# Kernel tuning notes

Hardware: AMD Instinct MI355X
Metric: run time of the kernel (lower is better)

## Reference

```python
"""One inference step of a hybrid decoder layer stack (Hymba-style parallel head groups).

Each layer: x + W_o [ GLA_heads(RMSNorm(x)) ; ConformerConv_groups(RMSNorm(x)) ]  (one combined input
projection whose columns are partitioned between the two mixers, one output projection), then
x + SwiGLU(RMSNorm(x)).  A final RMSNorm ends the trunk.

Inputs:
  x_prompt   (BATCH, SEQ, D_MODEL)         new sequences, positions 0..SEQ-1
  x_sample   (DEC_BATCH, DEC_SEQ, D_MODEL) new tokens at positions PAST_LEN..PAST_LEN+DEC_SEQ-1
  state_gla  (DEPTH, DEC_BATCH, N_HEADS_A, HEAD_K, HEAD_V)  GLA recurrent matrix state
  state_conv (DEPTH, DEC_BATCH, CONV_W-1, D_CONV)           last CONV_W-1 GLU outputs (depthwise conv input)
  weights (leading DEPTH axis except norm_final)
Outputs (tuple):
  y_prompt          (BATCH, SEQ, D_MODEL)
  y_sample          (DEC_BATCH, DEC_SEQ, D_MODEL)
  new_gla_prompt    (DEPTH, BATCH, N_HEADS_A, HEAD_K, HEAD_V)
  new_conv_prompt   (DEPTH, BATCH, CONV_W-1, D_CONV)
  new_gla_sample    (DEPTH, DEC_BATCH, N_HEADS_A, HEAD_K, HEAD_V)
  new_conv_sample   (DEPTH, DEC_BATCH, CONV_W-1, D_CONV)
"""
import jax, jax.numpy as jnp
from jax import lax
import numpy as np

D_MODEL = 2048
BATCH = 4
SEQ = 2048
DEPTH = 1
DEC_BATCH = 128
DEC_SEQ = 1

D_MIX = D_MODEL
D_A = D_MIX // 2
D_CONV = D_MIX - D_A
N_HEADS_A = 4
HEAD_V = D_A // N_HEADS_A
D_K = D_A // 2
HEAD_K = D_K // N_HEADS_A
GATE_RANK = 16
GATE_NORM = 16.0
CHUNK = 16
CONV_W = 31
D_FF = ((8 * D_MODEL // 3 + 255) // 256) * 256
IN_SIZES = (D_K, D_K, D_A, GATE_RANK, D_A, 2 * D_CONV)
IN_COLS = sum(IN_SIZES)
IN_SPLITS = tuple(int(s) for s in np.cumsum(IN_SIZES)[:-1])
RMS_EPS = 1e-6
LN_EPS = 1e-5


def rmsnorm(x, g):
    xf = x.astype(jnp.float32)
    y = xf * lax.rsqrt(jnp.mean(xf * xf, axis=-1, keepdims=True) + RMS_EPS)
    return (y * g.astype(jnp.float32)).astype(x.dtype)


def layernorm(x, g, b):
    xf = x.astype(jnp.float32)
    mu = jnp.mean(xf, axis=-1, keepdims=True)
    xc = xf - mu
    y = xc * lax.rsqrt(jnp.mean(xc * xc, axis=-1, keepdims=True) + LN_EPS)
    return (y * g.astype(jnp.float32) + b.astype(jnp.float32)).astype(x.dtype)


def gla_recurrence(q, k, v, log_a, s0):
    """Per-token gated linear attention S_t = diag(a_t) S_{t-1} + k_t^T v_t, o_t = q_t S_t,
    evaluated in chunks of CHUNK tokens (exact per-token causality inside each chunk).
    q,k,log_a: (B,T,H,DK); v: (B,T,H,DV); s0: (B,H,DK,DV). Returns o (B,T,H,DV) f32, S (B,H,DK,DV) f32."""
    B, T, H, DK = q.shape
    DV = v.shape[-1]
    n = -(-T // CHUNK)
    pad = n * CHUNK - T
    padf = lambda a: jnp.pad(a.astype(jnp.float32), ((0, 0), (0, pad), (0, 0), (0, 0)))
    to_chunks = lambda a: padf(a).reshape(B, n, CHUNK, H, a.shape[-1]).transpose(1, 0, 3, 2, 4)
    qc, kc, vc, gc = to_chunks(q), to_chunks(k), to_chunks(v), to_chunks(log_a)
    causal = jnp.tril(jnp.ones((CHUNK, CHUNK), dtype=bool))[:, :, None]

    def step(S, inp):
        qi, ki, vi, gi = inp
        b = jnp.cumsum(gi, axis=-2)
        diff = b[..., :, None, :] - b[..., None, :, :]
        decay = jnp.exp(jnp.where(causal, diff, -jnp.inf))
        A = jnp.einsum('bhid,bhjd,bhijd->bhij', qi, ki, decay)
        o = jnp.einsum('bhij,bhjv->bhiv', A, vi) + jnp.einsum('bhid,bhdv->bhiv', qi * jnp.exp(b), S)
        b_last = b[..., -1:, :]
        S = jnp.exp(b_last[..., 0, :])[..., None] * S + jnp.einsum(
            'bhjd,bhjv->bhdv', ki * jnp.exp(b_last - b), vi)
        return S, o

    S, o = lax.scan(step, s0.astype(jnp.float32), (qc, kc, vc, gc))
    o = o.transpose(1, 0, 3, 2, 4).reshape(B, n * CHUNK, H, DV)[:, :T]
    return o, S


def causal_depthwise_conv(u, buf, w, b):
    """u: (B,T,C) new rows; buf: (B,CONV_W-1,C) previous rows; w: (CONV_W,C); b: (C,)."""
    full = jnp.concatenate([buf.astype(u.dtype), u], axis=1)
    y = lax.conv_general_dilated(
        full, w.astype(u.dtype)[:, None, :], window_strides=(1,), padding='VALID',
        dimension_numbers=('NWC', 'WIO', 'NWC'), feature_group_count=u.shape[-1])
    return y + b.astype(u.dtype), full[:, -(CONV_W - 1):]


def hybrid_layer(x, s_gla, s_conv, norm_mix, w_in, w_gate_up, b_gate, gla_norm,
                 conv_w, conv_b, conv_ln_g, conv_ln_b, w_out, norm_ffn, w_ffn_in, w_ffn_out):
    B, T, _ = x.shape
    h = rmsnorm(x, norm_mix)
    z = h @ w_in
    q, k, v, g_lr, g_out, u = jnp.split(z, IN_SPLITS, axis=-1)
    q = q.reshape(B, T, N_HEADS_A, HEAD_K) * (HEAD_K ** -0.5)
    k = k.reshape(B, T, N_HEADS_A, HEAD_K)
    v = v.reshape(B, T, N_HEADS_A, HEAD_V)
    gate_logit = (g_lr @ w_gate_up + b_gate).astype(jnp.float32)
    log_a = (jax.nn.log_sigmoid(gate_logit) / GATE_NORM).reshape(B, T, N_HEADS_A, HEAD_K)
    o, S_new = gla_recurrence(q, k, v, log_a, s_gla)
    o = rmsnorm(o, gla_norm) * jax.nn.silu(g_out.reshape(B, T, N_HEADS_A, HEAD_V).astype(jnp.float32))
    o_a = o.reshape(B, T, D_A).astype(x.dtype)
    ua, ug = jnp.split(u, 2, axis=-1)
    glu = ua * jax.nn.sigmoid(ug)
    c, conv_buf_new = causal_depthwise_conv(glu, s_conv, conv_w, conv_b)
    c = jax.nn.silu(layernorm(c, conv_ln_g, conv_ln_b))
    x = x + jnp.concatenate([o_a, c], axis=-1) @ w_out
    hf = rmsnorm(x, norm_ffn) @ w_ffn_in
    f_gate, f_up = jnp.split(hf, 2, axis=-1)
    x = x + (jax.nn.silu(f_gate) * f_up) @ w_ffn_out
    return x, S_new.astype(x.dtype), conv_buf_new.astype(x.dtype)


def setup_inputs(seed: int = 0) -> dict:
    key = jax.random.key(seed)
    ks = jax.random.split(key, 20)
    nrm = lambda k, shape, s: jax.random.normal(k, shape, jnp.float32) * s
    return {
        "x_prompt": nrm(ks[0], (BATCH, SEQ, D_MODEL), 1.0),
        "x_sample": nrm(ks[1], (DEC_BATCH, DEC_SEQ, D_MODEL), 1.0),
        "state_gla": nrm(ks[2], (DEPTH, DEC_BATCH, N_HEADS_A, HEAD_K, HEAD_V), 0.5),
        "state_conv": nrm(ks[3], (DEPTH, DEC_BATCH, CONV_W - 1, D_CONV), 0.5),
        "norm_mix": 1.0 + nrm(ks[4], (DEPTH, D_MODEL), 0.02),
        "w_in": nrm(ks[5], (DEPTH, D_MODEL, IN_COLS), D_MODEL ** -0.5),
        "w_gate_up": nrm(ks[6], (DEPTH, GATE_RANK, D_K), GATE_RANK ** -0.5),
        "b_gate": nrm(ks[7], (DEPTH, D_K), 0.1),
        "gla_norm": 1.0 + nrm(ks[8], (DEPTH, HEAD_V), 0.02),
        "conv_w": nrm(ks[9], (DEPTH, CONV_W, D_CONV), CONV_W ** -0.5),
        "conv_b": nrm(ks[10], (DEPTH, D_CONV), 0.01),
        "conv_ln_g": 1.0 + nrm(ks[11], (DEPTH, D_CONV), 0.02),
        "conv_ln_b": nrm(ks[12], (DEPTH, D_CONV), 0.01),
        "w_out": nrm(ks[13], (DEPTH, D_MIX, D_MODEL), D_MIX ** -0.5),
        "norm_ffn": 1.0 + nrm(ks[14], (DEPTH, D_MODEL), 0.02),
        "w_ffn_in": nrm(ks[15], (DEPTH, D_MODEL, 2 * D_FF), D_MODEL ** -0.5),
        "w_ffn_out": nrm(ks[16], (DEPTH, D_FF, D_MODEL), D_FF ** -0.5),
        "norm_final": 1.0 + nrm(ks[17], (D_MODEL,), 0.02),
    }


def reference(x_prompt, x_sample, state_gla, state_conv, norm_mix, w_in, w_gate_up, b_gate,
              gla_norm, conv_w, conv_b, conv_ln_g, conv_ln_b, w_out, norm_ffn, w_ffn_in,
              w_ffn_out, norm_final):
    yp, ys = x_prompt, x_sample
    bp = x_prompt.shape[0]
    gla_p, conv_p, gla_s, conv_s = [], [], [], []
    for l in range(DEPTH):
        params = (norm_mix[l], w_in[l], w_gate_up[l], b_gate[l], gla_norm[l], conv_w[l], conv_b[l],
                  conv_ln_g[l], conv_ln_b[l], w_out[l], norm_ffn[l], w_ffn_in[l], w_ffn_out[l])
        s0 = jnp.zeros((bp, N_HEADS_A, HEAD_K, HEAD_V), jnp.float32)
        c0 = jnp.zeros((bp, CONV_W - 1, D_CONV), x_prompt.dtype)
        yp, sp, cp = hybrid_layer(yp, s0, c0, *params)
        ys, ss, cs = hybrid_layer(ys, state_gla[l], state_conv[l], *params)
        gla_p.append(sp)
        conv_p.append(cp)
        gla_s.append(ss)
        conv_s.append(cs)
    yp = rmsnorm(yp, norm_final)
    ys = rmsnorm(ys, norm_final)
    return (yp, ys, jnp.stack(gla_p), jnp.stack(conv_p), jnp.stack(gla_s), jnp.stack(conv_s))
```

## Files before the change

### kernel.hip

```cpp
#include <hip/hip_runtime.h>
#include <cstdio>
#include <cstdint>
constexpr int PG8_DUMMY = 0;
namespace pg8 {
#define PG8_LAS __attribute__((address_space(3)))
typedef unsigned short bf16_t;
typedef short bf16x8 __attribute__((ext_vector_type(8)));
typedef float f32x4 __attribute__((ext_vector_type(4)));
typedef unsigned u32x4 __attribute__((ext_vector_type(4)));
constexpr int BM = 256, BK = 64, HALF = 128, HTB = HALF * BK * 2  , STAGE_BYTES = 8 * HTB, NXCD = 8, WGM = 8;

__host__ __device__ __forceinline__ int lds_byte(int r, int c) { const int st = (r >> 4) * 2 + (c >> 5), rr = r & 15, cc = c & 31, ob = rr * 64 + cc * 2; return st * 1024 + (ob ^ (((ob >> 9) & 1) << 5)); }
__host__ __device__ __forceinline__ void stage_rc(int b, int& R, int& C) { const int st = b / 1024, sb = b % 1024, swz = sb ^ (((sb >> 9) & 1) << 5); R = (st >> 1) * 16 + swz / 64; C = (st & 1) * 32 + (swz % 64) / 2; }
__host__ __device__ __forceinline__ int perm32(int rho) { const int n = rho >> 4, i = rho & 15; return 8 * (i >> 2) + 4 * n + (i & 3); }

struct Unit { int pm, pn; };
struct Gemm { const bf16_t* A; const bf16_t* Bt; int M, N, K; };

struct StaticOrder {
    int nM, nN, nwg, G, c;
    __host__ __device__ void init(int M, int N, int G_, int c_) { nM = M / BM; nN = N / BM; nwg = nM * nN; G = G_; c = c_; }
    __host__ __device__ bool next(int i, Unit& u) const {
        const long L = (long)i * G + c; if (L >= nwg) return false;
        int wgid = (int)L; { const int q = nwg / NXCD, r = nwg % NXCD, xcd = wgid % NXCD, off = wgid / NXCD; wgid = (xcd < r ? xcd * (q + 1) : r * (q + 1) + (xcd - r) * q) + off; }
        const int nig = WGM * nN, gid = wgid / nig, fm = gid * WGM, gsz = (nM - fm) < WGM ? (nM - fm) : WGM;
        u.pm = fm + ((wgid % nig) % gsz); u.pn = (wgid % nig) / gsz; return true;
    }
    __device__ __forceinline__ void a_ready(const Unit&) const {}
    __device__ __forceinline__ void done(const Unit&) const {}
};
__device__ __forceinline__ unsigned cvt_pk_bf16(float lo, float hi) { unsigned r; asm volatile("v_cvt_pk_bf16_f32 %0, %1, %2" : "=v"(r) : "v"(lo), "v"(hi)); return r; }
typedef float f32x2 __attribute__((ext_vector_type(2)));
typedef unsigned u32x2v __attribute__((ext_vector_type(2)));
__device__ __forceinline__ float silu_f(float x) { return x * __builtin_amdgcn_rcpf(1.0f + __expf(-x)); }
struct EpiStoreBf16 {
    static constexpr bool PERM = true, AFTER_DRAIN = false;
    bf16_t* O; int ldc;
    __device__ __forceinline__ void operator()(const f32x4 (&acc)[2][2][4][2], const Unit& u, int wr, int wc, int fr, int fq) const {
        const int row0 = u.pm * BM + wr * 64 + fr, col0 = u.pn * BM + wc * 32 + 8 * fq;
#pragma unroll
        for (int ai = 0; ai < 2; ++ai)
#pragma unroll
            for (int m = 0; m < 4; ++m) { bf16_t* rowp = O + (size_t)(row0 + ai * HALF + m * 16) * ldc + col0;
#pragma unroll
                for (int bj = 0; bj < 2; ++bj) { const f32x4 v0 = acc[ai][bj][m][0], v1 = acc[ai][bj][m][1];
                    u32x4 w; w.x = cvt_pk_bf16(v0[0], v0[1]); w.y = cvt_pk_bf16(v0[2], v0[3]); w.z = cvt_pk_bf16(v1[0], v1[1]); w.w = cvt_pk_bf16(v1[2], v1[3]);
                    *(u32x4*)(rowp + bj * HALF) = w; } }
    }
};
struct EpiSwiglu {
    static constexpr bool PERM = true, AFTER_DRAIN = false;
    bf16_t* O; int ldc;
    __device__ __forceinline__ void operator()(const f32x4 (&acc)[2][2][4][2], const Unit& u, int wr, int wc, int fr, int fq) const {
        const int row0 = u.pm * BM + wr * 64 + fr, col0 = u.pn * HALF + wc * 32 + 8 * fq;
#pragma unroll
        for (int ai = 0; ai < 2; ++ai)
#pragma unroll
            for (int m = 0; m < 4; ++m) { bf16_t* rowp = O + (size_t)(row0 + ai * HALF + m * 16) * ldc + col0;
                float h[8];
#pragma unroll
                for (int n = 0; n < 2; ++n)
#pragma unroll
                    for (int e = 0; e < 4; ++e) h[4 * n + e] = silu_f(acc[ai][0][m][n][e]) * acc[ai][1][m][n][e];
                u32x4 w; w.x = cvt_pk_bf16(h[0], h[1]); w.y = cvt_pk_bf16(h[2], h[3]); w.z = cvt_pk_bf16(h[4], h[5]); w.w = cvt_pk_bf16(h[6], h[7]);
                *(u32x4*)rowp = w; }
    }
};
struct EpiResF32 {
    static constexpr bool PERM = false, AFTER_DRAIN = false;
    const float* base0; const float* base1; float* out; int ldc, msplit, mreal;
    __device__ __forceinline__ void operator()(const f32x4 (&acc)[2][2][4][2], const Unit& u, int wr, int wc, int fr, int fq) const {
        const int row0 = u.pm * BM + wr * 64 + fr, col0 = u.pn * BM + wc * 32 + 4 * fq;
#pragma unroll
        for (int ai = 0; ai < 2; ++ai)
#pragma unroll
            for (int m = 0; m < 4; ++m) { const int row = row0 + ai * HALF + m * 16;
                if (row < mreal) {
                    const float* bp = (row < msplit ? base0 + (size_t)row * ldc : base1 + (size_t)(row - msplit) * ldc) + col0; float* op = out + (size_t)row * ldc + col0;
                    f32x4 b[2][2];
#pragma unroll
                    for (int bj = 0; bj < 2; ++bj)
#pragma unroll
                        for (int n = 0; n < 2; ++n) b[bj][n] = *(const f32x4*)(bp + bj * HALF + n * 16);
#pragma unroll
                    for (int bj = 0; bj < 2; ++bj)
#pragma unroll
                        for (int n = 0; n < 2; ++n) *(f32x4*)(op + bj * HALF + n * 16) = b[bj][n] + acc[ai][bj][m][n];
                } }
    }
};
template <class Epi, class Sched, bool ALIGN_EPI = false, bool SP2 = false>
__device__ __forceinline__ void gemm_phase(PG8_LAS unsigned char* lds, const Gemm g, const Sched& S, const Epi& E) {
    const int tid = threadIdx.x, wid = __builtin_amdgcn_readfirstlane(tid >> 6), lane = tid & 63, wr = wid >> 2, wc = wid & 3, fr = lane & 15, fq = lane >> 4;
    const int K = g.K, nt = K / BK;
    unsigned voffA[2], voffB[2];
#pragma unroll
    for (int i = 0; i < 2; ++i) { int R, C; stage_rc(tid * 16 + i * 8192, R, C); const int Rb = Epi::PERM ? ((R & ~31) + perm32(R & 31)) : R;
        voffA[i] = (unsigned)(R * K + C) * 2u; voffB[i] = (unsigned)(Rb * K + C) * 2u; }
    const size_t kstep = (size_t)(BK * 2);
    const size_t hstep = (size_t)HALF * K * 2;
    const size_t tstep = 2 * hstep;
    const unsigned ldsw = (unsigned)wid * 1024u;
    const int aoff = lds_byte(wr * 64 + fr, fq * 8), boff = lds_byte(wc * 32 + fr, fq * 8);
#define PG8_SA(b, h) (((b) * 2 + (h)) * HTB)
#define PG8_SB(b, h) ((4 + (b) * 2 + (h)) * HTB)
#define PG8_STAGE(bufoff, gbase, voff) do { _Pragma("unroll") for (int _i = 0; _i < 2; ++_i) \
        __builtin_amdgcn_global_load_lds((const unsigned*)((const char*)(gbase) + (voff)[_i]), (PG8_LAS unsigned*)(lds + (bufoff) + ldsw + _i * 8192), 16, 0, 0); } while (0)
#define PG8_LDA(dst, b, h) do { _Pragma("unroll") for (int m = 0; m < 4; ++m) _Pragma("unroll") for (int k = 0; k < 2; ++k) dst[m][k] = *(const PG8_LAS bf16x8*)(lds + PG8_SA(b, h) + aoff + m * 2048 + k * 1024); } while (0)
#define PG8_LDB(dst, b, h) do { _Pragma("unroll") for (int n = 0; n < 2; ++n) _Pragma("unroll") for (int k = 0; k < 2; ++k) dst[n][k] = *(const PG8_LAS bf16x8*)(lds + PG8_SB(b, h) + boff + n * 2048 + k * 1024); } while (0)
#define PG8_MMA(ai, bj, At, Bt) do { __builtin_amdgcn_s_setprio(1); _Pragma("unroll") for (int m = 0; m < 4; ++m) _Pragma("unroll") for (int n = 0; n < 2; ++n) _Pragma("unroll") for (int k = 0; k < 2; ++k) \
        acc[ai][bj][m][n] = __builtin_amdgcn_mfma_f32_16x16x32_bf16(Bt[n][k], At[m][k], acc[ai][bj][m][n], 0, 0, 0); __builtin_amdgcn_s_setprio(0); } while (0)
#define PG8_WAIT_V(n) asm volatile("s_waitcnt vmcnt(" #n ")" ::: "memory")
#define PG8_WAIT_L(n) asm volatile("s_waitcnt lgkmcnt(" #n ")" ::: "memory")
#define PG8_BAR __builtin_amdgcn_s_barrier()
#define PG8_SCHED __builtin_amdgcn_sched_barrier(0)
    Unit cur, nxt; int ui = 0;
    if (!S.next(0, cur)) return;
    f32x4 acc[2][2][4][2];
#pragma unroll
    for (int a = 0; a < 2; ++a)
#pragma unroll
        for (int b = 0; b < 2; ++b)
#pragma unroll
            for (int m = 0; m < 4; ++m)
#pragma unroll
                for (int n = 0; n < 2; ++n) acc[a][b][m][n] = (f32x4){0.f, 0.f, 0.f, 0.f};
    bf16x8 At[4][2], B0[2][2], B1[2][2];
    const char* cA = (const char*)g.A + (size_t)cur.pm * tstep; const char* cB = (const char*)g.Bt + (size_t)cur.pn * tstep;
    S.a_ready(cur);
    if constexpr (SP2) {
        PG8_STAGE(PG8_SB(0, 0), cB, voffB); PG8_STAGE(PG8_SB(0, 1), cB + hstep, voffB); PG8_STAGE(PG8_SA(0, 0), cA, voffA); PG8_STAGE(PG8_SA(0, 1), cA + hstep, voffA);
        if (wr == 1) PG8_BAR;
        PG8_WAIT_V(2); PG8_BAR;
        PG8_STAGE(PG8_SB(1, 0), cB + kstep, voffB); PG8_STAGE(PG8_SA(1, 0), cA + kstep, voffA); PG8_STAGE(PG8_SB(1, 1), cB + hstep + kstep, voffB);
        PG8_WAIT_V(6); PG8_BAR;
    } else {
        PG8_STAGE(PG8_SB(0, 0), cB, voffB); PG8_STAGE(PG8_SA(0, 0), cA, voffA); PG8_STAGE(PG8_SB(0, 1), cB + hstep, voffB); PG8_STAGE(PG8_SA(0, 1), cA + hstep, voffA);
        if (wr == 1) PG8_BAR;
        PG8_WAIT_V(4); PG8_BAR;
        PG8_STAGE(PG8_SB(1, 0), cB + kstep, voffB); PG8_STAGE(PG8_SA(1, 0), cA + kstep, voffA); PG8_STAGE(PG8_SB(1, 1), cB + hstep + kstep, voffB);
        PG8_WAIT_V(6); PG8_BAR;
    }
    for (;;) {
        const bool has_next = S.next(ui + 1, nxt);
        const char* nA = has_next ? (const char*)g.A + (size_t)nxt.pm * tstep : cA; const char* nB = has_next ? (const char*)g.Bt + (size_t)nxt.pn * tstep : cB;
        for (int t = 0; t < nt; t += 2) {
            const bool last = (t == nt - 2);
            const char* a1 = cA + (size_t)(t + 1) * kstep;
            const char* a2 = last ? nA : cA + (size_t)(t + 2) * kstep; const char* b2 = last ? nB : cB + (size_t)(t + 2) * kstep;
            const char* a3 = a2 + kstep; const char* b3 = b2 + kstep;
            if (last && has_next) S.a_ready(nxt);
            if constexpr (SP2) {
            PG8_LDB(B0, 0, 0); PG8_LDB(B1, 0, 1); PG8_SCHED; PG8_LDA(At, 0, 0); PG8_STAGE(PG8_SA(1, 1), a1 + hstep, voffA);
            PG8_WAIT_V(8); PG8_WAIT_L(0); PG8_BAR; PG8_MMA(0, 0, At, B0); PG8_MMA(0, 1, At, B1); PG8_BAR; PG8_SCHED;
            PG8_LDA(At, 0, 1); PG8_STAGE(PG8_SB(0, 0), b2, voffB); PG8_STAGE(PG8_SB(0, 1), b2 + hstep, voffB); PG8_STAGE(PG8_SA(0, 0), a2, voffA);
            PG8_WAIT_V(8); PG8_WAIT_L(0); PG8_BAR; PG8_MMA(1, 0, At, B0); PG8_MMA(1, 1, At, B1); PG8_BAR; PG8_SCHED;
            PG8_LDB(B0, 1, 0); PG8_LDB(B1, 1, 1); PG8_SCHED; PG8_LDA(At, 1, 0); PG8_STAGE(PG8_SA(0, 1), a2 + hstep, voffA);
            PG8_WAIT_V(8); PG8_WAIT_L(0); PG8_BAR; PG8_MMA(0, 0, At, B0); PG8_MMA(0, 1, At, B1); PG8_BAR; PG8_SCHED;
            PG8_LDA(At, 1, 1); PG8_STAGE(PG8_SB(1, 0), b3, voffB); PG8_STAGE(PG8_SB(1, 1), b3 + hstep, voffB); PG8_STAGE(PG8_SA(1, 0), a3, voffA);
            PG8_WAIT_V(8); PG8_WAIT_L(0); PG8_BAR; PG8_MMA(1, 0, At, B0); PG8_MMA(1, 1, At, B1); PG8_BAR; PG8_SCHED;
            } else {
            PG8_LDB(B0, 0, 0); PG8_SCHED; PG8_LDA(At, 0, 0); PG8_STAGE(PG8_SA(1, 1), a1 + hstep, voffA);
            PG8_WAIT_L(8); PG8_BAR; PG8_WAIT_L(0); PG8_MMA(0, 0, At, B0); PG8_BAR; PG8_SCHED;
            PG8_LDB(B1, 0, 1); PG8_STAGE(PG8_SB(0, 0), b2, voffB);
            PG8_BAR; PG8_WAIT_L(0); PG8_MMA(0, 1, At, B1); PG8_BAR;
            PG8_LDA(At, 0, 1); PG8_STAGE(PG8_SA(0, 0), a2, voffA);
            PG8_BAR; PG8_WAIT_L(0); PG8_MMA(1, 0, At, B0); PG8_BAR; PG8_SCHED;
            PG8_STAGE(PG8_SB(0, 1), b2 + hstep, voffB);
            PG8_WAIT_V(6); PG8_BAR; PG8_MMA(1, 1, At, B1); PG8_BAR;
            PG8_LDB(B0, 1, 0); PG8_SCHED; PG8_LDA(At, 1, 0); PG8_STAGE(PG8_SA(0, 1), a2 + hstep, voffA);
            PG8_WAIT_L(8); PG8_BAR; PG8_WAIT_L(0); PG8_MMA(0, 0, At, B0); PG8_BAR; PG8_SCHED;
            PG8_LDB(B1, 1, 1); PG8_STAGE(PG8_SB(1, 0), b3, voffB);
            PG8_BAR; PG8_WAIT_L(0); PG8_MMA(0, 1, At, B1); PG8_BAR;
            PG8_LDA(At, 1, 1); PG8_STAGE(PG8_SA(1, 0), a3, voffA);
            PG8_BAR; PG8_WAIT_L(0); PG8_MMA(1, 0, At, B0); PG8_BAR; PG8_SCHED;
            PG8_STAGE(PG8_SB(1, 1), b3 + hstep, voffB);
            PG8_WAIT_V(6); PG8_BAR; PG8_MMA(1, 1, At, B1); PG8_BAR;
            }
        }
        if constexpr (ALIGN_EPI) { if (wr == 0) PG8_BAR; }
        if constexpr (!Epi::AFTER_DRAIN) { E(acc, cur, wr, wc, fr, fq); S.done(cur); }
        if (!has_next) break;
#pragma unroll
        for (int a = 0; a < 2; ++a)
#pragma unroll
            for (int b = 0; b < 2; ++b)
#pragma unroll
                for (int m = 0; m < 4; ++m)
#pragma unroll
                    for (int n = 0; n < 2; ++n) acc[a][b][m][n] = (f32x4){0.f, 0.f, 0.f, 0.f};
        cur = nxt; cA = nA; cB = nB; ++ui;
        if constexpr (ALIGN_EPI) { if (wr == 1) PG8_BAR; }
    }
    PG8_WAIT_V(0);
    if constexpr (!ALIGN_EPI) { if (wr == 0) PG8_BAR; }
    PG8_BAR;
    if constexpr (Epi::AFTER_DRAIN) { E.fused(acc, cur, wr, wc, fr, fq, lds, wid, lane); S.done(cur); }
#undef PG8_SA
#undef PG8_SB
#undef PG8_STAGE
#undef PG8_LDA
#undef PG8_LDB
#undef PG8_MMA
#undef PG8_WAIT_V
#undef PG8_WAIT_L
#undef PG8_BAR
#undef PG8_SCHED
}
}

constexpr int NWAVES = 8;
constexpr int DM = 2048, MP = 8192, MS = 128, MR = MP + MS  , MPAD = 8448  , SEQ = 2048, NB = 4;
constexpr int NH = 4, HK = 128, HV = 256, DK = 512, DA = 1024, DC_ = 1024, GR = 16, CW = 31, DFF = 5632;
constexpr int N1 = 5136, N1P = 5376;
constexpr int ZQ = 0, ZK = 512, ZV = 1024, ZGO = 2048, ZUA = 3072, ZUG = 4096, ZGL = 5120;
constexpr int CH = 64, NCH = SEQ / CH;
constexpr float RMS_EPS = 1e-6f, LN_EPS = 1e-5f;
constexpr size_t O_YP = 0, O_YS = (size_t)MP * DM, O_GP = O_YS + (size_t)MS * DM, O_CP = O_GP + (size_t)NB * NH * HK * HV, O_GS = O_CP + (size_t)NB * 30 * DC_,
                 O_CS = O_GS + (size_t)MS * NH * HK * HV, O_END = O_CS + (size_t)MS * 30 * DC_;
constexpr size_t MiB = 1u << 20;
constexpr size_t WS_CTL = 0, CTL_ZERO_BYTES = 1 * MiB;
constexpr size_t WS_W1 = 2 * MiB;
constexpr size_t WS_W2 = 23 * MiB;
constexpr size_t WS_W3 = 31 * MiB;
constexpr size_t WS_W4 = 75 * MiB;
constexpr size_t WS_H = 97 * MiB;
constexpr size_t WS_QT = WS_H, WS_KH = WS_H + 8 * MiB, WS_VT = WS_H + 16 * MiB;
constexpr size_t WS_Z = 130 * MiB;
constexpr size_t WS_MIX = 217 * MiB;
constexpr size_t WS_HID = 130 * MiB;
constexpr size_t WS_END = 250 * MiB;
static_assert(WS_Z + (size_t)MPAD * N1P * 2 <= WS_MIX && WS_HID + (size_t)MPAD * DFF * 2 <= WS_END && WS_W1 + (size_t)N1P * DM * 2 <= WS_W2 && WS_W3 + (size_t)2 * DFF * DM * 2 <= WS_W4 && WS_W4 + (size_t)DM * DFF * 2 <= WS_H, "d_ws map");
constexpr size_t DO_O32 = 0, DO_AM = 32 * MiB, DO_DC = 36 * MiB;
constexpr int CW_TMO = 0, CW_BAR = 4096;
constexpr int RING_OFF = 0, RING_BYTES = 131072;
constexpr int LDSCTL_OFF = RING_BYTES, MISC_OFF = LDSCTL_OFF + 320;
constexpr int LDS_BYTES = 147456;

#define GAS __attribute__((address_space(1)))
#define LAS __attribute__((address_space(3)))
typedef unsigned short bf16;
typedef unsigned v4u __attribute__((ext_vector_type(4)));
typedef unsigned v2u __attribute__((ext_vector_type(2)));
typedef float f32x4 __attribute__((ext_vector_type(4)));
typedef float f32x2 __attribute__((ext_vector_type(2)));
typedef short bf16x8 __attribute__((ext_vector_type(8)));
typedef GAS unsigned gu32;
typedef GAS unsigned long long gu64;
#define RLX_AGENT __ATOMIC_RELAXED, __HIP_MEMORY_SCOPE_AGENT
#define LDS_WAIT() asm volatile("s_waitcnt lgkmcnt(0)" ::: "memory")
#define VM_WAIT() asm volatile("s_waitcnt vmcnt(0)" ::: "memory")
__device__ __forceinline__ unsigned f2bf(float f) { unsigned u = __builtin_bit_cast(unsigned, f); return (u + 0x7fffu + ((u >> 16) & 1u)) >> 16; }
__device__ __forceinline__ unsigned pk2(float lo, float hi) { return f2bf(lo) | (f2bf(hi) << 16); }
__device__ __forceinline__ float bf2f(unsigned short b) { return __builtin_bit_cast(float, (unsigned)b << 16); }
__device__ __forceinline__ float bflo(unsigned w) { return __builtin_bit_cast(float, w << 16); }
__device__ __forceinline__ float bfhi(unsigned w) { return __builtin_bit_cast(float, w & 0xffff0000u); }
__device__ __forceinline__ float sigmoid_f(float x) { return __builtin_amdgcn_rcpf(1.0f + __expf(-x)); }
__device__ __forceinline__ float silu_f(float x) { return x * sigmoid_f(x); }
__device__ __forceinline__ float logsigmoid_f(float x) { return fminf(x, 0.f) - log1pf(__expf(-fabsf(x))); }
#define XB_TMO      128
#define XB_XCNT(j)  (256  + 64 * (j))
#define XB_XSUB(j)  (1280 + 64 * (j))
#define XB_XGEN(j)  (2304 + 64 * (j))
#define XB_TOP      3328
#define XB_TOPGEN   3392
#define XCD_BAR_WORDS 3456
#define XB_SPIN_CAP (1u << 18)
// ... 93 lines not shown

struct Frame {
    LAS unsigned char* lds;
    volatile LAS unsigned* MISC;
    gu32* ctl;
    int tid, lane, wave, vcu, G;
};
__device__ __forceinline__ float wave_sum(float v) {
#pragma unroll
    for (int o = 1; o < 64; o <<= 1) v += __shfl_xor(v, o);
    return v;
}
__device__ __forceinline__ float dot4(f32x4 a, f32x4 b) { return (a.x * b.x + a.y * b.y) + (a.z * b.z + a.w * b.w); }

template <int MAP> __device__ __forceinline__ int srccol(int n) {
    if (MAP == 1) return n < 2048 ? n : (n < 5120 ? n + 16 : (n < 5136 ? n - 3072 : -1));
    if (MAP == 3) { const int t = n >> 8, r = n & 255; return r < 128 ? 128 * t + r : DFF + 128 * t + (r - 128); }
    return n;
}
template <int MAP> __device__ __forceinline__ void p0_transpose_item(const float* W, int K, int Nsrc, int Ndst, bf16* WT, LAS float* scr, int item, int lane) {
    const int nblk = Ndst / 32, kb = item / nblk, nb = item % nblk, k0 = 64 * kb, n0 = 32 * nb;
    const int sc = srccol<MAP>(n0 + (lane & 31));
    const float* src = W + (size_t)k0 * Nsrc + (sc >= 0 ? sc : 0);
#pragma unroll 8
    for (int i = 0; i < 32; ++i) { const int kk = 2 * i + (lane >> 5); const float v = src[(size_t)kk * Nsrc]; scr[kk * 33 + (lane & 31)] = sc >= 0 ? v : 0.f; }
    LDS_WAIT(); asm volatile("" ::: "memory");
    const int c = lane & 7;
#pragma unroll
    for (int j = 0; j < 4; ++j) { const int n = (lane >> 3) + 8 * j; const LAS float* s = scr + (8 * c) * 33 + n;
        v4u o; o.x = pk2(s[0 * 33], s[1 * 33]); o.y = pk2(s[2 * 33], s[3 * 33]); o.z = pk2(s[4 * 33], s[5 * 33]); o.w = pk2(s[6 * 33], s[7 * 33]);
        *(GAS v4u*)(WT + (size_t)(n0 + n) * K + k0 + 8 * c) = o; }
    LDS_WAIT(); asm volatile("" ::: "memory");
}
__device__ __forceinline__ void rms_row_to_bf16(const float* xrow, const float* gain, bf16* orow, int lane) {
    const GAS f32x4* xr = (const GAS f32x4*)xrow + lane; const GAS f32x4* gr = (const GAS f32x4*)gain + lane;
    f32x4 v[8]; float s = 0.f;
#pragma unroll
    for (int j = 0; j < 8; ++j) { v[j] = xr[64 * j]; s += dot4(v[j], v[j]); }
    const float rstd = 1.0f / sqrtf(wave_sum(s) * (1.f / DM) + RMS_EPS);
    GAS v2u* o8 = (GAS v2u*)orow + lane;
#pragma unroll
    for (int j = 0; j < 8; ++j) { const f32x4 g = gr[64 * j]; v2u o; o.x = pk2(v[j].x * rstd * g.x, v[j].y * rstd * g.y); o.y = pk2(v[j].z * rstd * g.z, v[j].w * rstd * g.w); o8[64 * j] = o; }
}
__device__ __forceinline__ void rms_row_inplace(float* xrow, const float* gain, int lane) {
    GAS f32x4* xr = (GAS f32x4*)xrow + lane; const GAS f32x4* gr = (const GAS f32x4*)gain + lane;
    f32x4 v[8]; float s = 0.f;
#pragma unroll
    for (int j = 0; j < 8; ++j) { v[j] = xr[64 * j]; s += dot4(v[j], v[j]); }
    const float rstd = 1.0f / sqrtf(wave_sum(s) * (1.f / DM) + RMS_EPS);
#pragma unroll
    for (int j = 0; j < 8; ++j) { const f32x4 g = gr[64 * j]; xr[64 * j] = v[j] * rstd * g; }
}
__device__ __forceinline__ void p0_prologue(Frame& F, const Args& A) {
    LAS float* scr = (LAS float*)(F.lds + RING_OFF + F.wave * 16384);
    const int gw = F.vcu * NWAVES + F.wave, NGW = F.G * NWAVES;
    constexpr int I_1 = (DM / 64) * (N1P / 32), I_2 = (DM / 64) * (DM / 32), I_3 = (DM / 64) * (2 * DFF / 32), I_4 = (DFF / 64) * (DM / 32);
    constexpr int NITEMS = I_1 + I_2 + I_3 + I_4;
    for (int it = gw; it < NITEMS; it += NGW) {
        int r = it;
        if (r < I_1) { p0_transpose_item<1>(P_w_in, DM, N1, N1P, P_W1t, scr, r, F.lane); continue; } r -= I_1;
        if (r < I_2) { p0_transpose_item<0>(P_w_out, DM, DM, DM, P_W2t, scr, r, F.lane); continue; } r -= I_2;
        if (r < I_3) { p0_transpose_item<3>(P_w_ffn_in, DM, 2 * DFF, 2 * DFF, P_W3t, scr, r, F.lane); continue; } r -= I_3;
        p0_transpose_item<0>(P_w_ffn_out, DFF, DM, DM, P_W4t, scr, r, F.lane);
    }
    for (int m = gw; m < MPAD; m += NGW) {
        if (m < MR) rms_row_to_bf16(m < MP ? P_xp + (size_t)m * DM : P_xs + (size_t)(m - MP) * DM, P_norm_mix, P_H + (size_t)m * DM, F.lane);
        else { GAS v4u* o = (GAS v4u*)(P_H + (size_t)m * DM) + F.lane;
#pragma unroll
            for (int j = 0; j < 4; ++j) o[64 * j] = (v4u){0u, 0u, 0u, 0u}; }
    }
}

__device__ __forceinline__ void gla_prep_unit(Frame& F, const Args& A, int bh, int c) {
    const int tid = F.tid, b = bh >> 2, h = bh & 3, row0 = b * SEQ + c * CH;
    LAS float* GL = (LAS float*)(F.lds + RING_OFF);
    LAS float* BL = (LAS float*)(F.lds + RING_OFF + 4608);
    LAS bf16* QS = (LAS bf16*)(F.lds + RING_OFF + 8192);
    LAS bf16* KS = (LAS bf16*)(F.lds + RING_OFF + 25600);
    LAS bf16* VR = (LAS bf16*)(F.lds + RING_OFF + 43008);
    const size_t uc = (size_t)bh * NCH + c;
    const bf16* Zc = P_Z + (size_t)row0 * N1P;
// ... 185 lines not shown
#pragma unroll
        for (int m = 0; m < 4; ++m) { o[m] = (f32x4){0.f, 0.f, 0.f, 0.f};
#pragma unroll
            for (int ks = 0; ks < 2; ++ks) { const bf16x8 a = *(const GAS bf16x8*)(AMc + (16 * m + fr) * 64 + 32 * ks + 8 * fq); o[m] = __builtin_amdgcn_mfma_f32_16x16x32_bf16(a, vt[ks], o[m], 0, 0, 0); } }
        bf16x8 sb[4];
#pragma unroll
        for (int s = 0; s < 4; ++s) { v4u w; w.x = pk2(S[2 * s][0], S[2 * s][1]); w.y = pk2(S[2 * s][2], S[2 * s][3]); w.z = pk2(S[2 * s + 1][0], S[2 * s + 1][1]); w.w = pk2(S[2 * s + 1][2], S[2 * s + 1][3]); sb[s] = __builtin_bit_cast(bf16x8, w); }
#pragma unroll
        for (int m = 0; m < 4; ++m)
#pragma unroll
            for (int s = 0; s < 4; ++s) { const bf16x8 a = *(const GAS bf16x8*)(QTc + (16 * m + fr) * 128 + 32 * s + 8 * fq); o[m] = __builtin_amdgcn_mfma_f32_16x16x32_bf16(a, sb[s], o[m], 0, 0, 0); }
#pragma unroll
        for (int m = 0; m < 4; ++m)
#pragma unroll
            for (int r = 0; r < 4; ++r) P_O32[(size_t)(b * SEQ + c * CH + 16 * m + 4 * fq + r) * DA + h * HV + n0 + fr] = o[m][r];
#pragma unroll
        for (int dt = 0; dt < 8; ++dt) { const f32x4 dc = *(const GAS f32x4*)(DCc + 16 * dt + 4 * fq); S[dt] = S[dt] * dc;
#pragma unroll
            for (int ks = 0; ks < 2; ++ks) { const bf16x8 a = *(const GAS bf16x8*)(KHc + (16 * dt + fr) * 64 + 32 * ks + 8 * fq); S[dt] = __builtin_amdgcn_mfma_f32_16x16x32_bf16(a, vt[ks], S[dt], 0, 0, 0); } }
    }
#pragma unroll
    for (int dt = 0; dt < 8; ++dt)
#pragma unroll
        for (int r = 0; r < 4; ++r) P_out[O_GP + ((size_t)bh * HK + 16 * dt + 4 * fq + r) * HV + n0 + fr] = S[dt][r];
}
__device__ __forceinline__ void gla_onorm_item(Frame& F, const Args& A, int row, int h) {
    const int n4 = 4 * F.lane;
    const f32x4 o4 = *(const GAS f32x4*)(P_O32 + (size_t)row * DA + h * HV + n4);
    const float rstd = 1.0f / sqrtf(wave_sum(dot4(o4, o4)) * (1.f / HV) + RMS_EPS);
    const f32x4 gn = *(const GAS f32x4*)(P_gla_norm + n4); const v2u go = *(const GAS v2u*)(P_Z + (size_t)row * N1P + ZGO + h * HV + n4);
    v2u o; o.x = pk2(o4.x * rstd * gn.x * silu_f(bflo(go.x)), o4.y * rstd * gn.y * silu_f(bfhi(go.x))); o.y = pk2(o4.z * rstd * gn.z * silu_f(bflo(go.y)), o4.w * rstd * gn.w * silu_f(bfhi(go.y)));
    *(GAS v2u*)(P_MIX + (size_t)row * DM + h * HV + n4) = o;
}

#ifndef MK_N_LAUNCHES
#define MK_N_LAUNCHES 1
#endif
constexpr int N_PHASES = 10;
constexpr int N_LAUNCHES = MK_N_LAUNCHES;
__global__ void __launch_bounds__(NWAVES * 64, 2) hymba_fwd(Args args) {
    extern __shared__ __attribute__((aligned(16))) unsigned char lds[];
    Frame F;
    F.lds = (LAS unsigned char*)lds;
    F.MISC = (volatile LAS unsigned*)(F.lds + MISC_OFF);
    F.tid = threadIdx.x; F.lane = F.tid & 63; F.wave = __builtin_amdgcn_readfirstlane(F.tid >> 6);
    F.G = gridDim.x; { const int bx = blockIdx.x; F.vcu = (F.G % 8 == 0) ? (bx % 8) * (F.G / 8) + bx / 8 : bx; }
    const Args& A = args;
    F.ctl = (gu32*)(args.ws + WS_CTL);
    for (int u = F.tid; u < (LDS_BYTES - LDSCTL_OFF) / 4; u += NWAVES * 64) ((LAS unsigned*)(F.lds + LDSCTL_OFF))[u] = 0u;
    __syncthreads();
    XcdBarrier bar; bar.bar = (unsigned*)(F.ctl + CW_BAR); bar.x = 0; bar.st = nullptr;
    if (N_LAUNCHES == 1) bar = xcd_barrier_post((unsigned*)(F.ctl + CW_BAR), F.MISC + 8);
    const int lo = args.ph_lo, hi = args.ph_hi;
#ifndef REP_MASK
#define REP_MASK 0
#endif
#define REPS(k) (((REP_MASK >> (k)) & 1) ? 2 : 1)
#ifndef P2A_REP
#define P2A_REP 0
#endif
#ifndef P2A_MASK
#define P2A_MASK 15
#endif
#ifndef PH_MASK
#define PH_MASK 0x3ff
#endif
#define IN(k) (((PH_MASK >> (k)) & 1) && lo <= (k) && (k) < hi)
#define SEAM(k) do { if (IN(k) && IN((k) + 1)) xcd_barrier(bar); } while (0)
    const int gw = F.vcu * NWAVES + F.wave, NGW = F.G * NWAVES;

    if (IN(0)) for (int rep_ = 0; rep_ < REPS(0); ++rep_) { p0_prologue(F, A); }
    SEAM(0);
    if (IN(1)) for (int rep_ = 0; rep_ < REPS(1); ++rep_) {
        pg8::Gemm g{P_H, P_W1t, MPAD, N1P, DM}; pg8::StaticOrder S; S.init(MPAD, N1P, F.G, (int)blockIdx.x);
        pg8::EpiStoreBf16 E{P_Z, N1P};
        pg8::gemm_phase<pg8::EpiStoreBf16, pg8::StaticOrder, true, true>(F.lds + RING_OFF, g, S, E);
    }
    SEAM(1);
    if (IN(2)) for (int rep_ = 0; rep_ < REPS(2); ++rep_) {
        constexpr int U_PREP = NB * NH * NCH, U_CONVP = NB * (SEQ / 16), U_CONVS = MS, U_GLAS = MS * NH;
        for (int q_ = 0; q_ < ((P2A_REP & 1) ? 2 : 1); ++q_) if (P2A_MASK & 1) { for (int r = F.vcu; r < U_GLAS; r += F.G) gla_sample_item(F, A, r); }
        for (int q_ = 0; q_ < ((P2A_REP & 2) ? 2 : 1); ++q_) if (P2A_MASK & 2) { for (int r = F.vcu; r < U_PREP; r += F.G) gla_prep_unit(F, A, r / NCH, r % NCH); }
        for (int q_ = 0; q_ < ((P2A_REP & 4) ? 2 : 1); ++q_) if (P2A_MASK & 4) { for (int r = F.vcu; r < U_CONVP; r += F.G) conv_prompt_unit(F, A, r / (SEQ / 16), r % (SEQ / 16)); }
        { const int gw2 = F.vcu * NWAVES + F.wave; for (int r = gw2; r < NB * 30; r += F.G * NWAVES) conv_state_prompt_row(F, A, r / 30, r % 30); }
        for (int q_ = 0; q_ < ((P2A_REP & 8) ? 2 : 1); ++q_) if (P2A_MASK & 8) { for (int r = F.G - 1 - F.vcu; r < U_CONVS; r += F.G) conv_sample_unit(F, A, r); }
    }
    SEAM(2);
    if (IN(3)) for (int rep_ = 0; rep_ < REPS(3); ++rep_) {
        if (F.wave == 0) { for (int it = F.vcu; it < NB * NH * 16; it += F.G) gla_seq_item(F, A, it); }
    }
    SEAM(3);
    if (IN(4)) for (int rep_ = 0; rep_ < REPS(4); ++rep_) { for (int it = gw; it < MP * NH; it += NGW) gla_onorm_item(F, A, it >> 2, it & 3); }
    SEAM(4);
    if (IN(5)) for (int rep_ = 0; rep_ < REPS(5); ++rep_) {
        pg8::Gemm g{P_MIX, P_W2t, MPAD, DM, DM}; pg8::StaticOrder S; S.init(MPAD, DM, F.G, (int)blockIdx.x);
        pg8::EpiResF32 E{P_xp, P_xs, P_out, DM, MP, MR};
        pg8::gemm_phase<pg8::EpiResF32, pg8::StaticOrder, true, true>(F.lds + RING_OFF, g, S, E);
    }
    SEAM(5);
    if (IN(6)) for (int rep_ = 0; rep_ < REPS(6); ++rep_) { for (int m = gw; m < MR; m += NGW) rms_row_to_bf16(P_out + (size_t)m * DM, P_norm_ffn, P_H + (size_t)m * DM, F.lane); }
    SEAM(6);
    if (IN(7)) for (int rep_ = 0; rep_ < REPS(7); ++rep_) {
        pg8::Gemm g{P_H, P_W3t, MPAD, 2 * DFF, DM}; pg8::StaticOrder S; S.init(MPAD, 2 * DFF, F.G, (int)blockIdx.x);
        pg8::EpiSwiglu E{P_HID, DFF};
        pg8::gemm_phase<pg8::EpiSwiglu, pg8::StaticOrder, true, true>(F.lds + RING_OFF, g, S, E);
    }
    SEAM(7);
    if (IN(8)) for (int rep_ = 0; rep_ < REPS(8); ++rep_) {
        pg8::Gemm g{P_HID, P_W4t, MPAD, DM, DFF}; pg8::StaticOrder S; S.init(MPAD, DM, F.G, (int)blockIdx.x);
        pg8::EpiResF32 E{P_out, P_out, P_out, DM, MR, MR};
        pg8::gemm_phase<pg8::EpiResF32, pg8::StaticOrder, true, true>(F.lds + RING_OFF, g, S, E);
    }
    SEAM(8);
    if (IN(9)) for (int rep_ = 0; rep_ < REPS(9); ++rep_) { for (int m = gw; m < MR; m += NGW) rms_row_inplace(P_out + (size_t)m * DM, P_norm_final, F.lane); }
#undef IN
#undef SEAM
}

extern "C" void kernel_launch(void* const* d_in, const int* in_sizes, int n_in, void* d_out, int out_size, void* d_ws, size_t ws_size, hipStream_t stream) {
    static int grid = 0;
    if (grid == 0) {
        if (n_in != 18 || in_sizes[0] != MP * DM || (size_t)out_size != O_END || ws_size < WS_END) {
            fprintf(stderr, "kernel_launch: shape mismatch: n_in %d in0 %d out %d ws %zu (need %zu); nothing launched\n", n_in, n_in > 0 ? in_sizes[0] : -1, out_size, ws_size, (size_t)WS_END); grid = -1; return; }
        int dev = 0, cus = 0, per_cu = 0;
        if (hipGetDevice(&dev) != hipSuccess || hipDeviceGetAttribute(&cus, hipDeviceAttributeMultiprocessorCount, dev) != hipSuccess) { grid = -1; return; }
        if (hipFuncSetAttribute((const void*)hymba_fwd, hipFuncAttributeMaxDynamicSharedMemorySize, LDS_BYTES) != hipSuccess) { fprintf(stderr, "kernel_launch: hipFuncSetAttribute failed\n"); grid = -1; return; }
        if (hipOccupancyMaxActiveBlocksPerMultiprocessor(&per_cu, (const void*)hymba_fwd, NWAVES * 64, LDS_BYTES) != hipSuccess || per_cu < 1)
            fprintf(stderr, "kernel_launch: note: occupancy query reports %d workgroups per CU\n", per_cu);
        (void)hipGetLastError();
        grid = cus;
    }
    if (grid < 0) return;
    if (N_LAUNCHES == 1) { if (hipMemsetAsync((char*)d_ws + WS_CTL, 0, CTL_ZERO_BYTES, stream) != hipSuccess) return; }
    Args a{};
    for (int i = 0; i < 18; ++i) a.in[i] = (const float*)d_in[i];
    a.out = (float*)d_out; a.ws = (unsigned char*)d_ws;
    for (int li = 0; li < N_LAUNCHES; ++li) {
        a.ph_lo = (N_LAUNCHES == 1) ? 0 : li; a.ph_hi = (N_LAUNCHES == 1) ? N_PHASES : li + 1;
        hipLaunchKernelGGL(hymba_fwd, dim3(grid), dim3(NWAVES * 64), LDS_BYTES, stream, a);
        const hipError_t le = hipPeekAtLastError();
        if (le != hipSuccess) { fprintf(stderr, "kernel_launch: launch %d failed: %s\n", li, hipGetErrorName(le)); break; }
    }
}
```

Baseline: 1.171 ms.

## Split-K the decode tail tile of output and FFN-down GEMMs across idle workgroups

```diff
diff --git a/kernel.hip b/kernel.hip
--- a/kernel.hip
+++ b/kernel.hip
@@ -14,17 +14,18 @@
 __host__ __device__ __forceinline__ void stage_rc(int b, int& R, int& C) { const int st = b / 1024, sb = b % 1024, swz = sb ^ (((sb >> 9) & 1) << 5); R = (st >> 1) * 16 + swz / 64; C = (st & 1) * 32 + (swz % 64) / 2; }
 __host__ __device__ __forceinline__ int perm32(int rho) { const int n = rho >> 4, i = rho & 15; return 8 * (i >> 2) + 4 * n + (i & 3); }
 
-struct Unit { int pm, pn; };
+struct Unit { int pm, pn, k0, nk, mode, slot; };
 struct Gemm { const bf16_t* A; const bf16_t* Bt; int M, N, K; };
 
 struct StaticOrder {
+    static constexpr bool SK = false;
     int nM, nN, nwg, G, c;
-    __host__ __device__ void init(int M, int N, int G_, int c_) { nM = M / BM; nN = N / BM; nwg = nM * nN; G = G_; c = c_; }
-    __host__ __device__ bool next(int i, Unit& u) const {
-        const long L = (long)i * G + c; if (L >= nwg) return false;
-        int wgid = (int)L; { const int q = nwg / NXCD, r = nwg % NXCD, xcd = wgid % NXCD, off = wgid / NXCD; wgid = (xcd < r ? xcd * (q + 1) : r * (q + 1) + (xcd - r) * q) + off; }
+    __host__ __device__ __forceinline__ void init(int M, int N, int G_, int c_) { nM = M / BM; nN = N / BM; nwg = nM * nN; G = G_; c = c_; }
+    __host__ __device__ __forceinline__ bool next(int i, Unit& u) const {
+        const long L = (long)i * G + c; const bool ok = L < nwg;
+        int wgid = ok ? (int)L : 0; { const int q = nwg / NXCD, r = nwg % NXCD, xcd = wgid % NXCD, off = wgid / NXCD; wgid = (xcd < r ? xcd * (q + 1) : r * (q + 1) + (xcd - r) * q) + off; }
         const int nig = WGM * nN, gid = wgid / nig, fm = gid * WGM, gsz = (nM - fm) < WGM ? (nM - fm) : WGM;
-        u.pm = fm + ((wgid % nig) % gsz); u.pn = (wgid % nig) / gsz; return true;
+        u.pm = fm + ((wgid % nig) % gsz); u.pn = (wgid % nig) / gsz; return ok;
     }
     __device__ __forceinline__ void a_ready(const Unit&) const {}
     __device__ __forceinline__ void done(const Unit&) const {}
@@ -68,7 +69,7 @@
 };
 struct EpiResF32 {
     static constexpr bool PERM = false, AFTER_DRAIN = false;
-    const float* base0; const float* base1; float* out; int ldc, msplit, mreal;
+    const float* base0; const float* base1; float* out; int ldc, msplit, mreal; float* part;
     __device__ __forceinline__ void operator()(const f32x4 (&acc)[2][2][4][2], const Unit& u, int wr, int wc, int fr, int fq) const {
         const int row0 = u.pm * BM + wr * 64 + fr, col0 = u.pn * BM + wc * 32 + 4 * fq;
 #pragma unroll
@@ -88,7 +89,35 @@
                         for (int n = 0; n < 2; ++n) *(f32x4*)(op + bj * HALF + n * 16) = b[bj][n] + acc[ai][bj][m][n];
                 } }
     }
+    __device__ __forceinline__ void partial(const f32x4 (&acc)[2][2][4][2], const Unit& u, int wr, int wc, int fr, int fq) const {
+        float* pp = part + ((size_t)u.slot * HALF + wr * 64 + fr) * ldc + u.pn * BM + wc * 32 + 4 * fq;
+#pragma unroll
+        for (int m = 0; m < 4; ++m)
+#pragma unroll
+            for (int bj = 0; bj < 2; ++bj)
+#pragma unroll
+                for (int n = 0; n < 2; ++n) *(f32x4*)(pp + (size_t)(m * 16) * ldc + bj * HALF + n * 16) = acc[0][bj][m][n];
+    }
 };
+struct TailSplitOrder : StaticOrder {
+    static constexpr bool SK = true;
+    int nkp, npieces, ntfull;
+    __device__ __forceinline__ void init_ts(int Mfull, int N, int K, int G_, int c_, int nkp_) { init(Mfull, N, G_, c_); ntfull = K / BK; nkp = nkp_; npieces = nN * (ntfull / nkp_); }
+    __device__ __forceinline__ bool next(int i, Unit& u) const {
+        Unit t; t.pm = 0; t.pn = 0;
+        const bool full = StaticOrder::next(i, t);
+        const long p = (long)i * G + c - nwg; const bool piece = !full && p >= 0 && p < npieces;
+        const int pp = piece ? (int)p : 0, ks = pp / nN;
+        u.pm = full ? t.pm : nM; u.pn = full ? t.pn : pp - ks * nN; u.slot = full ? 0 : ks; u.k0 = full ? 0 : ks * nkp; u.nk = full ? ntfull : nkp; u.mode = full ? 0 : 3;
+        return full || piece;
+    }
+};
+#ifndef SKT_PUB
+#define SKT_PUB 1
+#endif
+#ifndef SKT_COMB
+#define SKT_COMB 1
+#endif
 template <class Epi, class Sched, bool ALIGN_EPI = false, bool SP2 = false>
 __device__ __forceinline__ void gemm_phase(PG8_LAS unsigned char* lds, const Gemm g, const Sched& S, const Epi& E) {
     const int tid = threadIdx.x, wid = __builtin_amdgcn_readfirstlane(tid >> 6), lane = tid & 63, wr = wid >> 2, wc = wid & 3, fr = lane & 15, fq = lane >> 4;
@@ -116,6 +145,7 @@
 #define PG8_SCHED __builtin_amdgcn_sched_barrier(0)
     Unit cur, nxt; int ui = 0;
     if (!S.next(0, cur)) return;
+    if constexpr (!Sched::SK) { cur.k0 = 0; cur.nk = nt; cur.mode = 0; cur.slot = 0; }
     f32x4 acc[2][2][4][2];
 #pragma unroll
     for (int a = 0; a < 2; ++a)
@@ -126,7 +156,7 @@
 #pragma unroll
                 for (int n = 0; n < 2; ++n) acc[a][b][m][n] = (f32x4){0.f, 0.f, 0.f, 0.f};
     bf16x8 At[4][2], B0[2][2], B1[2][2];
-    const char* cA = (const char*)g.A + (size_t)cur.pm * tstep; const char* cB = (const char*)g.Bt + (size_t)cur.pn * tstep;
+    const char* cA = (const char*)g.A + (size_t)cur.pm * tstep + (size_t)cur.k0 * kstep; const char* cB = (const char*)g.Bt + (size_t)cur.pn * tstep + (size_t)cur.k0 * kstep;
     S.a_ready(cur);
     if constexpr (SP2) {
         PG8_STAGE(PG8_SB(0, 0), cB, voffB); PG8_STAGE(PG8_SB(0, 1), cB + hstep, voffB); PG8_STAGE(PG8_SA(0, 0), cA, voffA); PG8_STAGE(PG8_SA(0, 1), cA + hstep, voffA);
@@ -143,9 +173,11 @@
     }
     for (;;) {
         const bool has_next = S.next(ui + 1, nxt);
-        const char* nA = has_next ? (const char*)g.A + (size_t)nxt.pm * tstep : cA; const char* nB = has_next ? (const char*)g.Bt + (size_t)nxt.pn * tstep : cB;
-        for (int t = 0; t < nt; t += 2) {
-            const bool last = (t == nt - 2);
+        if constexpr (!Sched::SK) { nxt.k0 = 0; nxt.nk = nt; nxt.mode = 0; nxt.slot = 0; }
+        const int ntc = cur.nk;
+        const char* nA = has_next ? (const char*)g.A + (size_t)nxt.pm * tstep + (size_t)nxt.k0 * kstep : cA; const char* nB = has_next ? (const char*)g.Bt + (size_t)nxt.pn * tstep + (size_t)nxt.k0 * kstep : cB;
+        for (int t = 0; t < ntc; t += 2) {
+            const bool last = (t == ntc - 2);
             const char* a1 = cA + (size_t)(t + 1) * kstep;
             const char* a2 = last ? nA : cA + (size_t)(t + 2) * kstep; const char* b2 = last ? nB : cB + (size_t)(t + 2) * kstep;
             const char* a3 = a2 + kstep; const char* b3 = b2 + kstep;
@@ -179,7 +211,10 @@
             }
         }
         if constexpr (ALIGN_EPI) { if (wr == 0) PG8_BAR; }
-        if constexpr (!Epi::AFTER_DRAIN) { E(acc, cur, wr, wc, fr, fq); S.done(cur); }
+        if constexpr (!Epi::AFTER_DRAIN) {
+            if constexpr (Sched::SK) { if (cur.mode == 3) E.partial(acc, cur, wr, wc, fr, fq); else E(acc, cur, wr, wc, fr, fq); }
+            else E(acc, cur, wr, wc, fr, fq);
+            S.done(cur); }
         if (!has_next) break;
 #pragma unroll
         for (int a = 0; a < 2; ++a)
@@ -232,7 +267,9 @@
 constexpr size_t WS_END = 250 * MiB;
 static_assert(WS_Z + (size_t)MPAD * N1P * 2 <= WS_MIX && WS_HID + (size_t)MPAD * DFF * 2 <= WS_END && WS_W1 + (size_t)N1P * DM * 2 <= WS_W2 && WS_W3 + (size_t)2 * DFF * DM * 2 <= WS_W4 && WS_W4 + (size_t)DM * DFF * 2 <= WS_H, "d_ws map");
 constexpr size_t DO_O32 = 0, DO_AM = 32 * MiB, DO_DC = 36 * MiB;
-constexpr int CW_TMO = 0, CW_BAR = 4096;
+constexpr int CW_TMO = 0, CW_BAR = 4096, CW_SK2 = 16384, CW_SK4 = 16384 + 264 * 64;
+constexpr size_t WS_SK2 = WS_Z, WS_SK4 = WS_W1;
+static_assert((size_t)32 * 128 * DM * 4 <= WS_MIX - WS_Z && WS_SK4 + (size_t)44 * 128 * DM * 4 <= WS_W4, "K-split slabs");
 constexpr int RING_OFF = 0, RING_BYTES = 131072;
 constexpr int LDSCTL_OFF = RING_BYTES, MISC_OFF = LDSCTL_OFF + 320;
 constexpr int LDS_BYTES = 147456;
@@ -392,21 +429,34 @@
         *(GAS v4u*)(WT + (size_t)(n0 + n) * K + k0 + 8 * c) = o; }
     LDS_WAIT(); asm volatile("" ::: "memory");
 }
-__device__ __forceinline__ void rms_row_to_bf16(const float* xrow, const float* gain, bf16* orow, int lane) {
+__device__ __forceinline__ void rms_row_to_bf16(const float* xrow, const float* gain, bf16* orow, int lane, const float* part = nullptr, int ns = 0, size_t pstride = 0, float* xout = nullptr) {
     const GAS f32x4* xr = (const GAS f32x4*)xrow + lane; const GAS f32x4* gr = (const GAS f32x4*)gain + lane;
     f32x4 v[8]; float s = 0.f;
 #pragma unroll
-    for (int j = 0; j < 8; ++j) { v[j] = xr[64 * j]; s += dot4(v[j], v[j]); }
+    for (int j = 0; j < 8; ++j) v[j] = xr[64 * j];
+    for (int k = 0; k < ns; ++k) { const GAS f32x4* pr = (const GAS f32x4*)(part + (size_t)k * pstride) + lane;
+#pragma unroll
+        for (int j = 0; j < 8; ++j) v[j] += pr[64 * j]; }
+    if (xout) { GAS f32x4* xo = (GAS f32x4*)xout + lane;
+#pragma unroll
+        for (int j = 0; j < 8; ++j) xo[64 * j] = v[j]; }
+#pragma unroll
+    for (int j = 0; j < 8; ++j) s += dot4(v[j], v[j]);
     const float rstd = 1.0f / sqrtf(wave_sum(s) * (1.f / DM) + RMS_EPS);
     GAS v2u* o8 = (GAS v2u*)orow + lane;
 #pragma unroll
     for (int j = 0; j < 8; ++j) { const f32x4 g = gr[64 * j]; v2u o; o.x = pk2(v[j].x * rstd * g.x, v[j].y * rstd * g.y); o.y = pk2(v[j].z * rstd * g.z, v[j].w * rstd * g.w); o8[64 * j] = o; }
 }
-__device__ __forceinline__ void rms_row_inplace(float* xrow, const float* gain, int lane) {
+__device__ __forceinline__ void rms_row_inplace(float* xrow, const float* gain, int lane, const float* part = nullptr, int ns = 0, size_t pstride = 0) {
     GAS f32x4* xr = (GAS f32x4*)xrow + lane; const GAS f32x4* gr = (const GAS f32x4*)gain + lane;
     f32x4 v[8]; float s = 0.f;
 #pragma unroll
-    for (int j = 0; j < 8; ++j) { v[j] = xr[64 * j]; s += dot4(v[j], v[j]); }
+    for (int j = 0; j < 8; ++j) v[j] = xr[64 * j];
+    for (int k = 0; k < ns; ++k) { const GAS f32x4* pr = (const GAS f32x4*)(part + (size_t)k * pstride) + lane;
+#pragma unroll
+        for (int j = 0; j < 8; ++j) v[j] += pr[64 * j]; }
+#pragma unroll
+    for (int j = 0; j < 8; ++j) s += dot4(v[j], v[j]);
     const float rstd = 1.0f / sqrtf(wave_sum(s) * (1.f / DM) + RMS_EPS);
 #pragma unroll
     for (int j = 0; j < 8; ++j) { const f32x4 g = gr[64 * j]; xr[64 * j] = v[j] * rstd * g; }
@@ -658,6 +708,7 @@
     v2u o; o.x = pk2(o4.x * rstd * gn.x * silu_f(bflo(go.x)), o4.y * rstd * gn.y * silu_f(bfhi(go.x))); o.y = pk2(o4.z * rstd * gn.z * silu_f(bflo(go.y)), o4.w * rstd * gn.w * silu_f(bfhi(go.y)));
     *(GAS v2u*)(P_MIX + (size_t)row * DM + h * HV + n4) = o;
 }
+constexpr int NKP2 = 2, NKP4 = 4;
 
 #ifndef MK_N_LAUNCHES
 #define MK_N_LAUNCHES 1
@@ -719,12 +770,14 @@
     if (IN(4)) for (int rep_ = 0; rep_ < REPS(4); ++rep_) { for (int it = gw; it < MP * NH; it += NGW) gla_onorm_item(F, A, it >> 2, it & 3); }
     SEAM(4);
     if (IN(5)) for (int rep_ = 0; rep_ < REPS(5); ++rep_) {
-        pg8::Gemm g{P_MIX, P_W2t, MPAD, DM, DM}; pg8::StaticOrder S; S.init(MPAD, DM, F.G, (int)blockIdx.x);
-        pg8::EpiResF32 E{P_xp, P_xs, P_out, DM, MP, MR};
-        pg8::gemm_phase<pg8::EpiResF32, pg8::StaticOrder, true, true>(F.lds + RING_OFF, g, S, E);
+        pg8::Gemm g{P_MIX, P_W2t, MPAD, DM, DM}; pg8::TailSplitOrder S; S.init_ts(MP, DM, DM, F.G, (int)blockIdx.x, NKP2);
+        pg8::EpiResF32 E{P_xp, P_xs, P_out, DM, MP, MP, (float*)(A.ws + WS_SK2)};
+        pg8::gemm_phase<pg8::EpiResF32, pg8::TailSplitOrder, true, true>(F.lds + RING_OFF, g, S, E);
     }
     SEAM(5);
-    if (IN(6)) for (int rep_ = 0; rep_ < REPS(6); ++rep_) { for (int m = gw; m < MR; m += NGW) rms_row_to_bf16(P_out + (size_t)m * DM, P_norm_ffn, P_H + (size_t)m * DM, F.lane); }
+    if (IN(6)) for (int rep_ = 0; rep_ < REPS(6); ++rep_) { for (int m = gw; m < MR; m += NGW) {
+        if (m < MP) rms_row_to_bf16(P_out + (size_t)m * DM, P_norm_ffn, P_H + (size_t)m * DM, F.lane);
+        else rms_row_to_bf16(P_xs + (size_t)(m - MP) * DM, P_norm_ffn, P_H + (size_t)m * DM, F.lane, (const float*)(A.ws + WS_SK2) + (size_t)(m - MP) * DM, (DM / 64) / NKP2, (size_t)128 * DM, P_out + (size_t)m * DM); } }
     SEAM(6);
     if (IN(7)) for (int rep_ = 0; rep_ < REPS(7); ++rep_) {
         pg8::Gemm g{P_H, P_W3t, MPAD, 2 * DFF, DM}; pg8::StaticOrder S; S.init(MPAD, 2 * DFF, F.G, (int)blockIdx.x);
@@ -733,12 +786,14 @@
     }
     SEAM(7);
     if (IN(8)) for (int rep_ = 0; rep_ < REPS(8); ++rep_) {
-        pg8::Gemm g{P_HID, P_W4t, MPAD, DM, DFF}; pg8::StaticOrder S; S.init(MPAD, DM, F.G, (int)blockIdx.x);
-        pg8::EpiResF32 E{P_out, P_out, P_out, DM, MR, MR};
-        pg8::gemm_phase<pg8::EpiResF32, pg8::StaticOrder, true, true>(F.lds + RING_OFF, g, S, E);
+        pg8::Gemm g{P_HID, P_W4t, MPAD, DM, DFF}; pg8::TailSplitOrder S; S.init_ts(MP, DM, DFF, F.G, (int)blockIdx.x, NKP4);
+        pg8::EpiResF32 E{P_out, P_out, P_out, DM, MP, MP, (float*)(A.ws + WS_SK4)};
+        pg8::gemm_phase<pg8::EpiResF32, pg8::TailSplitOrder, true, true>(F.lds + RING_OFF, g, S, E);
     }
     SEAM(8);
-    if (IN(9)) for (int rep_ = 0; rep_ < REPS(9); ++rep_) { for (int m = gw; m < MR; m += NGW) rms_row_inplace(P_out + (size_t)m * DM, P_norm_final, F.lane); }
+    if (IN(9)) for (int rep_ = 0; rep_ < REPS(9); ++rep_) { for (int m = gw; m < MR; m += NGW) {
+        if (m < MP) rms_row_inplace(P_out + (size_t)m * DM, P_norm_final, F.lane);
+        else rms_row_inplace(P_out + (size_t)m * DM, P_norm_final, F.lane, (const float*)(A.ws + WS_SK4) + (size_t)(m - MP) * DM, (DFF / 64) / NKP4, (size_t)128 * DM); } }
 #undef IN
 #undef SEAM
 }
```

Result: faster. 1.091 ms (-6.9%).
